# Kernel tuning notes

Measured on AMD Instinct MI355X. Metric: run time of the kernel, lower is better.

The kernel has to match this reference:

```python
import jax
import jax.numpy as jnp
from jax import lax
import numpy as np

D_MODEL = 1024
BATCH = 4
SEQ = 4096
DEPTH = 2

GRID_W = 64
CTX_LEN = 256

A_HEADS = 4
A_DK = 128
A_DV = 128
A_CHUNK = 64
LB_TINY = 1e-30
B_HEADS = 8
B_KV_HEADS = 2
B_GROUP = B_HEADS // B_KV_HEADS
B_HD = 64
B_QBLOCK = 128
ROPE_THETA = 10000.0
C_HEADS = 8
C_HD = 64
WIN_R = 8
WIN_C = 16

BRANCH_W = 512
N_BRANCH = 3
FFN_HIDDEN = ((8 * D_MODEL + 3 * 256 - 1) // (3 * 256)) * 256
EPS = 1e-6

SPLITS = (A_HEADS * A_DK, A_HEADS * A_DK, A_HEADS * A_DK, A_HEADS * A_DV, A_HEADS * A_DV,
          B_HEADS * B_HD, B_KV_HEADS * B_HD, B_KV_HEADS * B_HD,
          C_HEADS * C_HD, C_HEADS * C_HD, C_HEADS * C_HD,
          N_BRANCH * D_MODEL)
IN_WIDTH = sum(SPLITS)


def rmsnorm(x, w):
    xf = x.astype(jnp.float32)
    y = xf * lax.rsqrt(jnp.mean(xf * xf, axis=-1, keepdims=True) + EPS)
    return (y * w.astype(jnp.float32)).astype(x.dtype)


def project(u, w):
    return jnp.split(u @ w, np.cumsum(SPLITS)[:-1].tolist(), axis=-1)


def to_heads(a, h):
    bn, t, _ = a.shape
    return a.reshape(bn, t, h, -1).transpose(0, 2, 1, 3)


def merge_heads(o):
    bn, h, t, hd = o.shape
    return o.transpose(0, 2, 1, 3).reshape(bn, t, h * hd)


def merge_gqa_heads(o):
    bn, kv, g, t, hd = o.shape
    return o.transpose(0, 3, 1, 2, 4).reshape(bn, t, kv * g * hd)


def hgrn2_forget(z, lb):
    zf = z.astype(jnp.float32)
    lb = lb.astype(jnp.float32)
    log_f = jnp.logaddexp(jnp.log(lb + LB_TINY), jnp.log1p(-lb) + jax.nn.log_sigmoid(zf))
    k = (1.0 - lb) * jax.nn.sigmoid(-zf)
    return log_f, k


def hgrn2_prep(aq, af_f, af_b, ai, lb):
    q = to_heads(aq.astype(jnp.float32), A_HEADS) * (A_DK ** -0.5)
    lf_f, k_f = hgrn2_forget(af_f, lb[0])
    lf_b, k_b = hgrn2_forget(af_b, lb[1])
    v = to_heads(ai.astype(jnp.float32), A_HEADS)
    return (q, to_heads(lf_f, A_HEADS), to_heads(k_f, A_HEADS),
            to_heads(lf_b, A_HEADS), to_heads(k_b, A_HEADS), v)


def gla_chunked(q, k, v, log_f, s0):
    bn, h, t, dk = q.shape
    dv = v.shape[-1]
    n = t // A_CHUNK

    def chunks(a):
        return jnp.moveaxis(a.reshape(bn, h, n, A_CHUNK, a.shape[-1]), 2, 0)

    tri = jnp.tril(jnp.ones((A_CHUNK, A_CHUNK), dtype=bool))

    def step(s, inp):
        qc, kc, vc, gc = inp
        b = jnp.cumsum(gc, axis=2)
        bl = b[:, :, -1:, :]
        o_inter = jnp.einsum('bhtk,bhkv->bhtv', qc * jnp.exp(b), s)
        diff = b[:, :, :, None, :] - b[:, :, None, :, :]
        decay = jnp.where(tri[:, :, None], jnp.exp(jnp.minimum(diff, 0.0)), 0.0)
        scores = jnp.einsum('bhtsk,bhsk->bhts', qc[:, :, :, None, :] * decay, kc)
        o_intra = jnp.einsum('bhts,bhsv->bhtv', scores, vc)
        s_new = jnp.exp(bl[:, :, 0, :])[..., None] * s + jnp.einsum('bhsk,bhsv->bhkv', kc * jnp.exp(bl - b), vc)
        return s_new, o_inter + o_intra

    s_fin, o = lax.scan(step, s0, (chunks(q), chunks(k), chunks(v), chunks(log_f)))
    o = jnp.moveaxis(o, 0, 2).reshape(bn, h, t, dv)
    return o, s_fin


def hgrn2_bidir(q, lf_f, k_f, lf_b, k_b, v, s_f0, s_b0):
    o_f, s_f = gla_chunked(q, k_f, v, lf_f, s_f0)
    flip = lambda a: jnp.flip(a, axis=2)
    o_b, s_b = gla_chunked(flip(q), flip(k_b), flip(v), flip(lf_b), s_b0)
    return o_f + flip(o_b), s_f, s_b


def hgrn2_readout(o, og, gn):
    bn, h, t, dv = o.shape
    g = og.reshape(bn, t, h, dv).astype(jnp.float32)
    y = rmsnorm(o.transpose(0, 2, 1, 3), gn) * jax.nn.silu(g)
    return y.reshape(bn, t, h * dv).astype(og.dtype)


def axial_rope(t):
    pos = jnp.arange(t)
    row = (pos // GRID_W).astype(jnp.float32)
    col = (pos % GRID_W).astype(jnp.float32)
    n = B_HD // 4
    inv = ROPE_THETA ** (-jnp.arange(n, dtype=jnp.float32) / n)
    ang = jnp.concatenate([row[:, None] * inv, col[:, None] * inv], axis=-1)
    return jnp.cos(ang), jnp.sin(ang)


def apply_rope(x, cos, sin):
    bn, t, h, hd = x.shape
    xp = x.astype(jnp.float32).reshape(bn, t, h, hd // 2, 2)
    x1, x2 = xp[..., 0], xp[..., 1]
    cs = cos[None, :, None, :]
    sn = sin[None, :, None, :]
    out = jnp.stack([x1 * cs - x2 * sn, x1 * sn + x2 * cs], axis=-1).reshape(bn, t, h, hd)
    return out.astype(x.dtype)


def gqa_prep(bq, bk, bv, qn, kn, rope):
    bn, t, _ = bq.shape
    q = rmsnorm(bq.reshape(bn, t, B_HEADS, B_HD), qn)
    k = rmsnorm(bk.reshape(bn, t, B_KV_HEADS, B_HD), kn)
    if rope is not None:
        q = apply_rope(q, rope[0], rope[1])
        k = apply_rope(k, rope[0], rope[1])
    q = q.reshape(bn, t, B_KV_HEADS, B_GROUP, B_HD).transpose(0, 2, 3, 1, 4)
    k = k.transpose(0, 2, 1, 3)
    v = bv.reshape(bn, t, B_KV_HEADS, B_HD).transpose(0, 2, 1, 3)
    return q, k, v


def softmax_attend(q, k, v):
    s = jnp.einsum('bngqd,bnkd->bngqk', q, k).astype(jnp.float32) * (q.shape[-1] ** -0.5)
    p = jax.nn.softmax(s, axis=-1).astype(v.dtype)
    return jnp.einsum('bngqk,bnkd->bngqd', p, v)


def gqa_latent(q, k, v):
    bn, kv, g, t, hd = q.shape
    nb = t // B_QBLOCK
    qb = jnp.moveaxis(q.reshape(bn, kv, g, nb, B_QBLOCK, hd), 3, 0)
    ob = lax.map(lambda qi: softmax_attend(qi, k, v), qb)
    return jnp.moveaxis(ob, 0, 3).reshape(bn, kv, g, t, hd)


def nat_prep(cq, ck, cv, qn, kn):
    bn, t, _ = cq.shape
    q = rmsnorm(cq.reshape(bn, t, C_HEADS, C_HD), qn).transpose(0, 2, 1, 3)
    k = rmsnorm(ck.reshape(bn, t, C_HEADS, C_HD), kn).transpose(0, 2, 1, 3)
    v = cv.reshape(bn, t, C_HEADS, C_HD).transpose(0, 2, 1, 3)
    return q, k, v


def neighborhood_latent(q, k, v, kc, vc, bias_tab):
    bn, h, t, hd = q.shape
    rows = t // GRID_W
    kr = min(WIN_R, rows)
    nw = kr * WIN_C
    col = jnp.arange(GRID_W)
    c0 = jnp.clip(col - WIN_C // 2, 0, GRID_W - WIN_C)
    win_cols = c0[:, None] + jnp.arange(WIN_C)
    dc = win_cols - col[:, None] + (WIN_C - 1)
    bias_tab = bias_tab.astype(jnp.float32)
    scale = hd ** -0.5

    def row_block(r):
        r0 = jnp.clip(r - kr // 2, 0, rows - kr)
        win_rows = r0 + jnp.arange(kr)
        idx = (win_rows[None, :, None] * GRID_W + win_cols[:, None, :]).reshape(GRID_W, nw)
        dr = win_rows - r + (WIN_R - 1)
        bias = bias_tab[:, dr[None, :, None], dc[:, None, :]].reshape(h, GRID_W, nw)
        qr = lax.dynamic_slice_in_dim(q, r * GRID_W, GRID_W, axis=2)
        kg = k[:, :, idx, :]
        vg = v[:, :, idx, :]
        s_win = jnp.einsum('bhqd,bhqkd->bhqk', qr, kg).astype(jnp.float32) * scale + bias
        s_ctx = jnp.einsum('bhqd,bhcd->bhqc', qr, kc).astype(jnp.float32) * scale
        p = jax.nn.softmax(jnp.concatenate([s_win, s_ctx], axis=-1), axis=-1).astype(v.dtype)
        return (jnp.einsum('bhqk,bhqkd->bhqd', p[..., :nw], vg)
                + jnp.einsum('bhqc,bhcd->bhqd', p[..., nw:], vc))

    out = lax.map(row_block, jnp.arange(rows))
    return jnp.moveaxis(out, 0, 2).reshape(bn, h, t, hd)


def merge_branches(ya, yb, yc, gates, w_br, w_o):
    bn, t, _ = ya.shape
    y = jnp.stack([ya, yb, yc], axis=2)
    proj = jnp.einsum('btkw,kwd->btkd', y, w_br)
    g = jax.nn.sigmoid(gates.reshape(bn, t, N_BRANCH, -1))
    return jnp.sum(g * proj, axis=2) @ w_o


def swiglu(h, w_gu, w_d):
    a, b = jnp.split(h @ w_gu, 2, axis=-1)
    return (jax.nn.silu(a) * b) @ w_d


def setup_inputs(seed: int = 0) -> dict:
    key = jax.random.key(seed)
    ks = jax.random.split(key, 20)
    nrm = jax.random.normal
    d = D_MODEL
    f32 = jnp.float32
    return {
        'x': nrm(ks[0], (BATCH, SEQ, d), f32),
        'c': nrm(ks[1], (BATCH, d), f32),
        'ctx': nrm(ks[2], (BATCH, CTX_LEN, d), f32),
        'c_ctx': nrm(ks[3], (d,), f32),
        'w_mod': nrm(ks[4], (DEPTH, d, 6 * d), f32) * (0.5 * d ** -0.5),
        'b_mod': nrm(ks[5], (DEPTH, 6 * d), f32) * 0.02,
        'norm_mix': 1.0 + 0.1 * nrm(ks[6], (DEPTH, d), f32),
        'norm_ffn': 1.0 + 0.1 * nrm(ks[7], (DEPTH, d), f32),
        'w_in': nrm(ks[8], (DEPTH, d, IN_WIDTH), f32) * d ** -0.5,
        'lb_raw': nrm(ks[9], (DEPTH, 2, A_HEADS * A_DK), f32),
        'gn_a': 1.0 + 0.1 * nrm(ks[10], (DEPTH, A_DV), f32),
        'qn_b': 1.0 + 0.1 * nrm(ks[11], (DEPTH, B_HD), f32),
        'kn_b': 1.0 + 0.1 * nrm(ks[12], (DEPTH, B_HD), f32),
        'qn_c': 1.0 + 0.1 * nrm(ks[13], (DEPTH, C_HD), f32),
        'kn_c': 1.0 + 0.1 * nrm(ks[14], (DEPTH, C_HD), f32),
        'rel_bias': 0.5 * nrm(ks[15], (DEPTH, C_HEADS, 2 * WIN_R - 1, 2 * WIN_C - 1), f32),
        'w_branch': nrm(ks[16], (DEPTH, N_BRANCH, BRANCH_W, d), f32) * BRANCH_W ** -0.5,
        'w_out': nrm(ks[17], (DEPTH, d, d), f32) * d ** -0.5,
        'w_gate_up': nrm(ks[18], (DEPTH, d, 2 * FFN_HIDDEN), f32) * d ** -0.5,
        'w_down': nrm(ks[19], (DEPTH, FFN_HIDDEN, d), f32) * FFN_HIDDEN ** -0.5,
    }


def reference(x, c, ctx, c_ctx, w_mod, b_mod, norm_mix, norm_ffn, w_in, lb_raw, gn_a,
              qn_b, kn_b, qn_c, kn_c, rel_bias, w_branch, w_out, w_gate_up, w_down):
    bn, t, _ = x.shape
    rope = axial_rope(t)
    lbp = jax.nn.softmax(lb_raw.astype(jnp.float32), axis=0)
    lb_all = jnp.clip(jnp.cumsum(lbp, axis=0) - lbp[:1], 0.0, 1.0 - 1e-6)
    s_zero = jnp.zeros((bn, A_HEADS, A_DK, A_DV), jnp.float32)
    xc = ctx
    for l in range(DEPTH):
        ctx_next = l < DEPTH - 1
        mod = (jax.nn.silu(c) @ w_mod[l] + b_mod[l])[:, None, :]
        mod_c = jax.nn.silu(c_ctx) @ w_mod[l] + b_mod[l]
        sh1, sc1, g1, sh2, sc2, g2 = jnp.split(mod, 6, axis=-1)
        csh1, csc1, cg1, csh2, csc2, cg2 = jnp.split(mod_c, 6, axis=-1)
        u = rmsnorm(x, norm_mix[l]) * (1.0 + sc1) + sh1
        uc = rmsnorm(xc, norm_mix[l]) * (1.0 + csc1) + csh1
        aq, af_f, af_b, ai, ag, bq, bk, bv, cq, ck, cv, gt = project(u, w_in[l])
        caq, caf_f, caf_b, cai, cag, cbq, cbk, cbv, ccq, cck, ccv, cgt = project(uc, w_in[l])

        o_a_ctx, s_f, s_b = hgrn2_bidir(*hgrn2_prep(caq, caf_f, caf_b, cai, lb_all[l]), s_zero, s_zero)
        o_a, _, _ = hgrn2_bidir(*hgrn2_prep(aq, af_f, af_b, ai, lb_all[l]), s_f, s_b)
        ya = hgrn2_readout(o_a, ag, gn_a[l])

        qb, kb, vb = gqa_prep(bq, bk, bv, qn_b[l], kn_b[l], rope)
        qbc, kbc, vbc = gqa_prep(cbq, cbk, cbv, qn_b[l], kn_b[l], None)
        yb = merge_gqa_heads(gqa_latent(qb, jnp.concatenate([kb, kbc], axis=2),
# ... rest of the reference not shown
```

## Files before the change

kernel.hip:

```cpp
#include <hip/hip_runtime.h>
#include <hip/hip_cooperative_groups.h>
#include <cstdio>
namespace cg = cooperative_groups;

typedef short bf16x8 __attribute__((ext_vector_type(8)));
typedef short s16x4 __attribute__((ext_vector_type(4)));
typedef float f32x16 __attribute__((ext_vector_type(16)));
typedef float f32x2 __attribute__((ext_vector_type(2)));
typedef __bf16 bf16x2_t __attribute__((ext_vector_type(2)));
typedef unsigned short bf16_t;
#define DI __device__ __forceinline__
#define MFMA(a, b, c) __builtin_amdgcn_mfma_f32_32x32x16_bf16((a), (b), (c), 0, 0, 0)

constexpr int D = 1024, NB = 4, SEQ = 4096, CL = 256, PT = 4352, NT = NB * PT;
constexpr int INW = 7936, INW2 = 8448, PW = 5376, FH = 2816, GU = 5632;
constexpr float EPS = 1e-6f;

constexpr size_t SZ512 = (size_t)NT * 512 * 2;
constexpr size_t SZ128 = (size_t)NT * 128 * 2;
constexpr size_t O_WIN = 0;
constexpr size_t O_WBR = O_WIN + (size_t)INW2 * D * 2;
constexpr size_t O_WOUT = O_WBR + (size_t)3 * D * 512 * 2;
constexpr size_t O_WGU = O_WOUT + (size_t)D * D * 2;
constexpr size_t O_WD = O_WGU + (size_t)GU * D * 2;
constexpr size_t O_UO = O_WD + (size_t)D * FH * 2;
constexpr size_t O_P = O_UO + (size_t)NT * 1024 * 2;
constexpr size_t O_QHF = O_P;
constexpr size_t O_KTF = O_QHF + SZ512;
constexpr size_t O_QHB = O_KTF + SZ512;
constexpr size_t O_KTB = O_QHB + SZ512;
constexpr size_t O_VA = O_KTB + SZ512;
constexpr size_t O_OG = O_VA + SZ512;
constexpr size_t O_BQ = O_OG + SZ512;
constexpr size_t O_CQ = O_BQ + SZ512;
constexpr size_t O_CK = O_CQ + SZ512;
constexpr size_t O_CVT = O_CK + SZ512;
constexpr size_t O_BK = O_CVT + SZ512;
constexpr size_t O_BVT = O_BK + SZ128;
constexpr size_t O_EBL = O_BVT + SZ128;
constexpr size_t O_XC = O_EBL + (size_t)2 * (NT / 32) * 512 * 4;
constexpr size_t O_MOD = O_XC + (size_t)NB * CL * D * 4;
constexpr size_t O_ROPE = O_MOD + (size_t)2 * 5 * 6144 * 4;
constexpr size_t O_CTR = O_ROPE + 64 * 16 * 2 * 4;
constexpr size_t O_BAR = O_CTR + (64 + 4 * 4096) * 4;
constexpr size_t WS_END = O_BAR + 16384;
constexpr size_t O_M = O_QHB;
constexpr size_t O_ACT = O_P;

constexpr int LDS_BYTES = 73728;
constexpr int LSTR = 72;

struct Params {
  const float* x; const float* c; const float* ctx; const float* c_ctx; const float* w_mod; const float* b_mod;
  const float* norm_mix; const float* norm_ffn; const float* w_in; const float* lb_raw; const float* gn_a;
  const float* qn_b; const float* kn_b; const float* qn_c; const float* kn_c; const float* rel_bias;
  const float* w_branch; const float* w_out; const float* w_gate_up; const float* w_down;
  float* out; unsigned char* ws;
};


typedef const unsigned long long __attribute__((address_space(4))) karg_t;
DI unsigned long long karg(int i) { return *(volatile karg_t*)((karg_t*)__builtin_amdgcn_kernarg_segment_ptr() + i); }
DI int tid_() { int t = threadIdx.x; asm volatile("" : "+v"(t)); return t; }
DI unsigned pack2(float a, float b) {
  f32x2 v = {a, b};
  bf16x2_t r = __builtin_convertvector(v, bf16x2_t);
  return __builtin_bit_cast(unsigned, r);
}
// ... 106 lines not shown
    GEMM_STEP(c0, c1, d0, d1, GT_FRAGS(a0, a1, b0, b1, 3), *(uint4*)(da_ + 32 * LSTR) = S##a1, *(uint4*)(db_ + 32 * LSTR) = S##b1) \
    GEMM_STEP(e0, e1, f0, f1, , *(uint4*)(da_ + 64 * LSTR) = S##a2, *(uint4*)(db_ + 64 * LSTR) = S##b2) \
    GEMM_STEP(a0, a1, b0, b1, , *(uint4*)(da_ + 96 * LSTR) = S##a3, *(uint4*)(db_ + 96 * LSTR) = S##b3) }
  const int nk = K >> 6;
  const int fo = (lane & 31) * LSTR + (lane >> 5) * 8;
  GT_LOAD(p, 0)
  GT_LOAD(q, 64)
  GT_STORE(p, 0)
  __syncthreads();
  for (int kt = 0; kt < nk; kt += 2) {
    GT_LOAD(p, min(kt + 2, nk - 1) * 64)
    GT_COMPUTE(0, q, 1)
    __syncthreads();
    GT_LOAD(q, min(kt + 3, nk - 1) * 64)
    GT_COMPUTE(1, p, 0)
    __syncthreads();
  }
}
DI void zero_acc(f32x16 (&acc)[2][2]) {
#pragma unroll
  for (int i = 0; i < 2; ++i)
#pragma unroll
    for (int j = 0; j < 2; ++j)
#pragma unroll
      for (int r = 0; r < 16; ++r) acc[i][j][r] = 0.f;
}

DI void cvt_tile(const float* __restrict__ src, int ldsrc, int k0, int scol0a, int scol0b, bf16_t* __restrict__ dst, int K, int n0,
                 unsigned char* smem) {
  float* t = (float*)smem;
  const int tid = tid_();
  {
    const int kk = tid >> 4, c4 = (tid & 15) * 4;
    const int sc = (c4 < 32) ? (scol0a + c4) : (scol0b + c4 - 32);
#pragma unroll
    for (int i = 0; i < 4; ++i) {
      const int k = kk + i * 16;
      float4 v = *(const float4*)(src + (size_t)(k0 + k) * ldsrc + sc);
      t[k * 65 + c4 + 0] = v.x; t[k * 65 + c4 + 1] = v.y; t[k * 65 + c4 + 2] = v.z; t[k * 65 + c4 + 3] = v.w;
    }
  }
  __syncthreads();
  {
    const int n = tid >> 2, kq = (tid & 3) * 16;
    unsigned o[8];
#pragma unroll
    for (int j = 0; j < 8; ++j) o[j] = pack2(t[(kq + 2 * j) * 65 + n], t[(kq + 2 * j + 1) * 65 + n]);
    bf16_t* d = dst + (size_t)(n0 + n) * K + k0 + kq;
    *(uint4*)d = make_uint4(o[0], o[1], o[2], o[3]);
    *(uint4*)(d + 8) = make_uint4(o[4], o[5], o[6], o[7]);
  }
  __syncthreads();
}
constexpr int CVT_ITEMS = 2112 + 384 + 256 + 1408 + 704;
DI void cvt_item(const Params& p, int l, int it, unsigned char* smem) {
  unsigned char* ws = ((unsigned char*)(__attribute__((address_space(1))) unsigned char*)karg(21));
  if (it < 2112) {
    const int kt = it & 15, nt = it >> 4;
    int ca, cb;
    if (nt < 16) { ca = 32 * nt; cb = 512 + 32 * nt; }
    else if (nt < 32) { ca = 32 * (nt - 16); cb = 1024 + 32 * (nt - 16); }
    else { ca = 64 * (nt - 32) + 1536; cb = ca + 32; }
    cvt_tile(((const float*)(const __attribute__((address_space(1))) float*)karg(8)) + (size_t)l * D * INW, INW, kt * 64, ca, cb, (bf16_t*)(ws + O_WIN), D, nt * 64, smem);
    return;
  }
  it -= 2112;
  if (it < 384) {
    const int kb = it / 128, r = it % 128, kt = r & 7, nt = r >> 3;
    cvt_tile(((const float*)(const __attribute__((address_space(1))) float*)karg(16)) + ((size_t)l * 3 + kb) * 512 * D, D, kt * 64, nt * 64, nt * 64 + 32, (bf16_t*)(ws + O_WBR) + (size_t)kb * D * 512, 512, nt * 64, smem);
    return;
  }
  it -= 384;
  if (it < 256) {
    const int kt = it & 15, nt = it >> 4;
    cvt_tile(((const float*)(const __attribute__((address_space(1))) float*)karg(17)) + (size_t)l * D * D, D, kt * 64, nt * 64, nt * 64 + 32, (bf16_t*)(ws + O_WOUT), D, nt * 64, smem);
    return;
  }
  it -= 256;
  if (it < 1408) {
    const int kt = it & 15, nt = it >> 4;
    const int tile = nt >> 1, wn = nt & 1;
    const int hid = tile * 64 + wn * 32;
    cvt_tile(((const float*)(const __attribute__((address_space(1))) float*)karg(18)) + (size_t)l * D * GU, GU, kt * 64, hid, FH + hid, (bf16_t*)(ws + O_WGU), D, nt * 64, smem);
    return;
  }
  it -= 1408;
  {
    const int kt = it % 44, nt = it / 44;
    cvt_tile(((const float*)(const __attribute__((address_space(1))) float*)karg(19)) + (size_t)l * FH * D, D, kt * 64, nt * 64, nt * 64 + 32, (bf16_t*)(ws + O_WD), FH, nt * 64, smem);
  }
}
DI void mod_item(const Params& p, int it, unsigned char* smem) {
  float* sc = (float*)smem;
  float* red = sc + 5 * 1024;
  const int tid = tid_();
  const int l = it / 192, cb = it % 192;
  for (int i = tid; i < 5 * 1024; i += 256) {
    const int r = i >> 10, k = i & 1023;
    const float v = (r < 4) ? ((const float*)(const __attribute__((address_space(1))) float*)karg(1))[r * 1024 + k] : ((const float*)(const __attribute__((address_space(1))) float*)karg(3))[k];
    sc[i] = siluf_(v);
  }
  __syncthreads();
  const int c = tid & 31, kg = tid >> 5;
  const int col = cb * 32 + c;
  const float* w = ((const float*)(const __attribute__((address_space(1))) float*)karg(4)) + (size_t)l * D * 6144 + col;
  float a0 = 0, a1 = 0, a2 = 0, a3 = 0, a4 = 0;
#pragma unroll 8
  for (int k = kg * 128; k < kg * 128 + 128; ++k) {
    const float wv = w[(size_t)k * 6144];
    a0 += sc[k] * wv; a1 += sc[1024 + k] * wv; a2 += sc[2048 + k] * wv; a3 += sc[3072 + k] * wv; a4 += sc[4096 + k] * wv;
  }
  red[(kg * 5 + 0) * 32 + c] = a0; red[(kg * 5 + 1) * 32 + c] = a1; red[(kg * 5 + 2) * 32 + c] = a2;
  red[(kg * 5 + 3) * 32 + c] = a3; red[(kg * 5 + 4) * 32 + c] = a4;
  __syncthreads();
  if (tid < 160) {
    const int r = tid >> 5, cc = tid & 31;
    float s = 0;
#pragma unroll
    for (int g = 0; g < 8; ++g) s += red[(g * 5 + r) * 32 + cc];
    const int colo = cb * 32 + cc;
    float* modf = (float*)(((unsigned char*)(__attribute__((address_space(1))) unsigned char*)karg(21)) + O_MOD);
    modf[((size_t)l * 5 + r) * 6144 + colo] = s + ((const float*)(const __attribute__((address_space(1))) float*)karg(5))[l * 6144 + colo];
  }
  __syncthreads();
}

DI const float* xrow_ptr(const Params& p, int l, int stage, int row) {
  const int b = row / PT, q = row % PT;
  if (q < CL) {
    const size_t o = ((size_t)b * CL + q) * D;
    return (l == 0 && stage == 0) ? ((const float*)(const __attribute__((address_space(1))) float*)karg(2)) + o : (const float*)(((unsigned char*)(__attribute__((address_space(1))) unsigned char*)karg(21)) + O_XC) + o;
  }
  const size_t o = ((size_t)b * SEQ + (q - CL)) * D;
  return (l == 0 && stage == 0) ? ((const float*)(const __attribute__((address_space(1))) float*)karg(0)) + o : ((float*)(__attribute__((address_space(1))) float*)karg(20)) + o;
}
DI void norm_row(const Params& p, int l, int stage, int row, const float* __restrict__ nw, int shoff, int scoff) {
  const int lane = tid_() & 63;
  const float* xr = xrow_ptr(p, l, stage, row);
  const int b = row / PT, q = row % PT;
  const float* modf = (const float*)(((unsigned char*)(__attribute__((address_space(1))) unsigned char*)karg(21)) + O_MOD) + ((size_t)l * 5 + (q < CL ? 4 : b)) * 6144;
  float4 v[4];
  float ss = 0.f;
#pragma unroll
  for (int i = 0; i < 4; ++i) {
    v[i] = *(const float4*)(xr + i * 256 + lane * 4);
    ss += v[i].x * v[i].x + v[i].y * v[i].y + v[i].z * v[i].z + v[i].w * v[i].w;
  }
#pragma unroll
  for (int m = 1; m < 64; m <<= 1) ss += shx(ss, m);
  const float rs = rsqrtf(ss * (1.f / 1024.f) + EPS);
  bf16_t* dst = (bf16_t*)(((unsigned char*)(__attribute__((address_space(1))) unsigned char*)karg(21)) + O_UO) + (size_t)row * 1024;
#pragma unroll
  for (int i = 0; i < 4; ++i) {
    const int k = i * 256 + lane * 4;
    const float4 wv = *(const float4*)(nw + k);
    const float4 sc = *(const float4*)(modf + scoff + k);
    const float4 sh = *(const float4*)(modf + shoff + k);
    const float y0 = v[i].x * rs * wv.x * (1.f + sc.x) + sh.x;
    const float y1 = v[i].y * rs * wv.y * (1.f + sc.y) + sh.y;
    const float y2 = v[i].z * rs * wv.z * (1.f + sc.z) + sh.z;
    const float y3 = v[i].w * rs * wv.w * (1.f + sc.w) + sh.w;
    *(uint2*)(dst + k) = make_uint2(pack2(y0, y1), pack2(y2, y3));
  }
}

DI void store4T(bf16_t* base, float a, float b, float c, float d) { *(uint2*)base = make_uint2(pack2(a, b), pack2(c, d)); }

DI void inproj_epilogue(const Params& p, int l, f32x16 (&acc)[2][2], int m0w, int n0w) {
  unsigned char* ws = ((unsigned char*)(__attribute__((address_space(1))) unsigned char*)karg(21));
  const int lane = tid_() & 63, ln = lane & 31, h = lane >> 5;
  if (n0w < 2048) {
    const int dir = n0w >> 10, ch = ((n0w & 1023) >> 6) * 32 + ln;
    float lb = 0.f;
    if (l == 1) {
      const float* lbr = ((const float*)(const __attribute__((address_space(1))) float*)karg(9));
      lb = fminf(sigmoidf_(lbr[(2 + dir) * 512 + ch] - lbr[dir * 512 + ch]), 1.f - 1e-6f);
    }
    bf16_t* qd = (bf16_t*)(ws + (dir ? O_QHB : O_QHF));
    bf16_t* kd = (bf16_t*)(ws + (dir ? O_KTB : O_KTF));
    float* ebl = (float*)(ws + O_EBL) + (size_t)dir * (NT / 32) * 512;
#pragma unroll
    for (int i = 0; i < 2; ++i) {
      const int r0 = m0w + i * 32;
      float kk[16], g2[16], gs[4], gp[4];
#pragma unroll
      for (int r = 0; r < 16; ++r) {
        kk[r] = (1.f - lb) * sigmoidf_(-acc[i][1][r]);
        g2[r] = __log2f(fmaxf(1.f - kk[r], 1e-30f));
      }
#pragma unroll
      for (int rg = 0; rg < 4; ++rg) { gs[rg] = (g2[rg * 4] + g2[rg * 4 + 1]) + (g2[rg * 4 + 2] + g2[rg * 4 + 3]); gp[rg] = shx(gs[rg], 32); }
      const float total = ((gs[0] + gp[0]) + (gs[1] + gp[1])) + ((gs[2] + gp[2]) + (gs[3] + gp[3]));
      float pre = 0.f;
#pragma unroll
      for (int rg = 0; rg < 4; ++rg) {
        float run = pre + (h ? gp[rg] : 0.f);
#pragma unroll
        for (int i4 = 0; i4 < 4; ++i4) {
          const int r = rg * 4 + i4;
          run += g2[r];
          const float bj = dir ? (total - run + g2[r]) : run;
          const size_t o = (size_t)(r0 + rg * 8 + h * 4 + i4) * 512 + ch;
          qd[o] = tobf(acc[i][0][r] * 0.08838834764831845f * __builtin_amdgcn_exp2f(bj));
          kd[o] = tobf(kk[r] * __builtin_amdgcn_exp2f(fminf(-bj, 115.f)));
        }
        pre += gs[rg] + gp[rg];
      }
      if (h == 0) ebl[(size_t)(r0 >> 5) * 512 + ch] = __builtin_amdgcn_exp2f(total);
    }
    return;
  }
  if (n0w < 2560) {
    bf16_t* vt = (bf16_t*)(ws + O_VA);
#pragma unroll
    for (int i = 0; i < 2; ++i)
#pragma unroll
      for (int rg = 0; rg < 4; ++rg) {
        const int row = m0w + i * 32 + rg * 8 + h * 4;
        const int b = row / PT, q = row % PT;
#pragma unroll
        for (int j = 0; j < 2; ++j) {
          const int ch = (n0w & 511) + j * 32 + ln;
          store4T(vt + ((size_t)b * 512 + ch) * PT + q, acc[i][j][rg * 4 + 0], acc[i][j][rg * 4 + 1], acc[i][j][rg * 4 + 2], acc[i][j][rg * 4 + 3]);
        }
      }
    return;
  }
  if (n0w < 3072) {
    bf16_t* dst = (bf16_t*)(ws + O_OG);
    const int cg0 = n0w & 511;
#pragma unroll
    for (int j = 0; j < 2; ++j)
#pragma unroll
      for (int i = 0; i < 2; ++i)
#pragma unroll
        for (int r = 0; r < 16; ++r) {
          const int row = m0w + i * 32 + (r >> 2) * 8 + h * 4 + (r & 3);
          dst[(size_t)row * 512 + cg0 + j * 32 + ln] = tobf(acc[i][j][r]);
        }
    return;
  }
  n0w -= 512;
  int kind, head;
  if (n0w < 3072) { kind = 0; head = (n0w - 2560) >> 6; }
  else if (n0w < 3200) { kind = 1; head = (n0w - 3072) >> 6; }
  else if (n0w < 3328) { kind = 2; head = (n0w - 3200) >> 6; }
  else if (n0w < 3840) { kind = 3; head = (n0w - 3328) >> 6; }
  else if (n0w < 4352) { kind = 4; head = (n0w - 3840) >> 6; }
  else { kind = 5; head = (n0w - 4352) >> 6; }
  if (kind == 2 || kind == 5) {
    bf16_t* vt = (bf16_t*)(ws + (kind == 2 ? O_BVT : O_CVT));
    const int nch = (kind == 2) ? 128 : 512;
#pragma unroll
    for (int i = 0; i < 2; ++i)
#pragma unroll
      for (int rg = 0; rg < 4; ++rg) {
        const int row = m0w + i * 32 + rg * 8 + h * 4;
        const int b = row / PT, q = row % PT;
#pragma unroll
        for (int j = 0; j < 2; ++j) {
          const int ch = head * 64 + j * 32 + ln;
          store4T(vt + ((size_t)b * nch + ch) * PT + q, acc[i][j][rg * 4 + 0], acc[i][j][rg * 4 + 1], acc[i][j][rg * 4 + 2], acc[i][j][rg * 4 + 3]);
        }
      }
    return;
  }
  const float* nwp = (kind == 0 ? ((const float*)(const __attribute__((address_space(1))) float*)karg(11)) : kind == 1 ? ((const float*)(const __attribute__((address_space(1))) float*)karg(12)) : kind == 3 ? ((const float*)(const __attribute__((address_space(1))) float*)karg(13)) : ((const float*)(const __attribute__((address_space(1))) float*)karg(14))) + l * 64;
  const float nw0 = nwp[ln], nw1 = nwp[32 + ln];
  const float qscale = (kind == 0 || kind == 3) ? 0.125f * 1.4426950408889634f : 1.f;
  const bool rope = (kind <= 1);
  const float* ropet = (const float*)(ws + O_ROPE);
  bf16_t* dst; int dstride;
  if (kind == 0) { dst = (bf16_t*)(ws + O_BQ); dstride = 512; }
  else if (kind == 1) { dst = (bf16_t*)(ws + O_BK); dstride = 128; }
  else if (kind == 3) { dst = (bf16_t*)(ws + O_CQ); dstride = 512; }
  else { dst = (bf16_t*)(ws + O_CK); dstride = 512; }
#pragma unroll
  for (int i = 0; i < 2; ++i)
#pragma unroll
    for (int r = 0; r < 16; ++r) {
      const int row = m0w + i * 32 + (r >> 2) * 8 + h * 4 + (r & 3);
      float v0 = acc[i][0][r], v1 = acc[i][1][r];
      float ss = v0 * v0 + v1 * v1;
      ss += shx(ss, 1); ss += shx(ss, 2); ss += shx(ss, 4); ss += shx(ss, 8); ss += shx(ss, 16);
      const float rs = rsqrtf(ss * (1.f / 64.f) + EPS);
      v0 = v0 * rs * nw0; v1 = v1 * rs * nw1;
      if (rope) {
        const int q = row % PT;
        const float p0 = shx(v0, 1), p1 = shx(v1, 1);
        if (q >= CL) {
          const int t = q - CL, gr = t >> 6, gc = t & 63;
          const int fj = ln >> 1;
          const float2 cs0 = *(const float2*)(ropet + (gr * 16 + fj) * 2);
          const float2 cs1 = *(const float2*)(ropet + (gc * 16 + fj) * 2);
          if (ln & 1) { v0 = p0 * cs0.y + v0 * cs0.x; v1 = p1 * cs1.y + v1 * cs1.x; }
          else { v0 = v0 * cs0.x - p0 * cs0.y; v1 = v1 * cs1.x - p1 * cs1.y; }
        }
      }
      dst[(size_t)row * dstride + head * 64 + ln] = tobf(v0 * qscale);
      dst[(size_t)row * dstride + head * 64 + 32 + ln] = tobf(v1 * qscale);
    }
}

DI void inproj_epilogue_tr(int l, f32x16 (&acc)[2][2], int m0w, int n0w) {
  unsigned char* ws = ((unsigned char*)(__attribute__((address_space(1))) unsigned char*)karg(21));
  const int lane = tid_() & 63, ln = lane & 31, h = lane >> 5;
  if (n0w < 3072) {
    bf16_t* dst = (bf16_t*)(ws + O_OG);
#pragma unroll
    for (int i = 0; i < 2; ++i) {
      bf16_t* dr = dst + (size_t)(m0w + i * 32 + ln) * 512 + (n0w & 511) + h * 4;
#pragma unroll
      for (int j = 0; j < 2; ++j)
#pragma unroll
        for (int rg = 0; rg < 4; ++rg)
          *(uint2*)(dr + j * 32 + rg * 8) = make_uint2(pack2(acc[i][j][rg * 4 + 0], acc[i][j][rg * 4 + 1]), pack2(acc[i][j][rg * 4 + 2], acc[i][j][rg * 4 + 3]));
    }
    return;
  }
  n0w -= 512;
  int kind, head;
  if (n0w < 3072) { kind = 0; head = (n0w - 2560) >> 6; }
  else if (n0w < 3200) { kind = 1; head = (n0w - 3072) >> 6; }
  else if (n0w < 3840) { kind = 3; head = (n0w - 3328) >> 6; }
  else { kind = 4; head = (n0w - 3840) >> 6; }
  const float* nwp = ((const float*)(const __attribute__((address_space(1))) float*)karg(kind == 0 ? 11 : kind == 1 ? 12 : kind == 3 ? 13 : 14)) + l * 64;
  float4 wv[2][4];
#pragma unroll
  for (int j = 0; j < 2; ++j)
#pragma unroll
    for (int rg = 0; rg < 4; ++rg) wv[j][rg] = *(const float4*)(nwp + j * 32 + rg * 8 + h * 4);
  const float qscale = (kind == 0 || kind == 3) ? 0.125f * 1.4426950408889634f : 1.f;
  const bool rope = (kind <= 1);
  const float* ropet = (const float*)(ws + O_ROPE);
  bf16_t* dst; int dstride;
  if (kind == 0) { dst = (bf16_t*)(ws + O_BQ); dstride = 512; }
  else if (kind == 1) { dst = (bf16_t*)(ws + O_BK); dstride = 128; }
  else if (kind == 3) { dst = (bf16_t*)(ws + O_CQ); dstride = 512; }
  else { dst = (bf16_t*)(ws + O_CK); dstride = 512; }
#pragma unroll
  for (int i = 0; i < 2; ++i) {
    const int row = m0w + i * 32 + ln;
    float ss = 0.f;
#pragma unroll
    for (int j = 0; j < 2; ++j)
#pragma unroll
      for (int r = 0; r < 16; ++r) ss += acc[i][j][r] * acc[i][j][r];
    ss += shx(ss, 32);
    const float rs = rsqrtf(ss * (1.f / 64.f) + EPS);
    const int q = row % PT;
    const bool lat = (q >= CL);
    const int t = q - CL, gr = t >> 6, gc = t & 63;
    bf16_t* dr = dst + (size_t)row * dstride + head * 64 + h * 4;
#pragma unroll
    for (int j = 0; j < 2; ++j)
#pragma unroll
      for (int rg = 0; rg < 4; ++rg) {
        float v0 = acc[i][j][rg * 4 + 0] * rs * wv[j][rg].x, v1 = acc[i][j][rg * 4 + 1] * rs * wv[j][rg].y;
        float v2 = acc[i][j][rg * 4 + 2] * rs * wv[j][rg].z, v3 = acc[i][j][rg * 4 + 3] * rs * wv[j][rg].w;
        if (rope && lat) {
          const int pos = (j == 0) ? gr : gc;
          const float4 cs = *(const float4*)(ropet + (pos * 16 + rg * 4 + h * 2) * 2);
          const float a0 = v0 * cs.x - v1 * cs.y, a1 = v0 * cs.y + v1 * cs.x;
          const float a2 = v2 * cs.z - v3 * cs.w, a3 = v2 * cs.w + v3 * cs.z;
          v0 = a0; v1 = a1; v2 = a2; v3 = a3;
        }
        *(uint2*)(dr + j * 32 + rg * 8) = make_uint2(pack2(v0 * qscale, v1 * qscale), pack2(v2 * qscale, v3 * qscale));
      }
  }
}

constexpr int AQS = 136, ATS = 40;
constexpr int A_QH = 0, A_KT = A_QH + 32 * AQS * 2, A_KBT = A_KT + 32 * AQS * 2, A_VT = A_KBT + 128 * ATS * 2, A_EBL = A_VT + 128 * ATS * 2;
// ... 303 lines not shown
      a.q = (bf16_t*)(ws + O_CQ) + hd * 64;
      a.k = (const bf16_t*)(ws + O_CK) + hd * 64; a.kstride = 512;
      a.vt = (const bf16_t*)(ws + O_CVT) + ((size_t)b * 512 + hd * 64) * PT;
    }
    a.kbase_row = b * PT; a.qrow = b * PT + qb * 128 + w * 32;
    a.ntiles = 4; a.nwin = 4; a.win_p0 = 0;
    a.m0 = (kc == 0) ? attn_m0(11, 12, l) : attn_m0(13, 14, l);
    attn_run(a, smem);
  }
}

DI void readout_row(const Params& p, int l, int row) {
  const int lane = tid_() & 63;
  unsigned char* ws = ((unsigned char*)(__attribute__((address_space(1))) unsigned char*)karg(21));
  bf16_t* og = (bf16_t*)(ws + O_OG) + (size_t)row * 512;
  const uint4 f4 = *(const uint4*)((const bf16_t*)(ws + O_QHF) + (size_t)row * 512 + lane * 8);
  const uint4 b4 = *(const uint4*)((const bf16_t*)(ws + O_QHB) + (size_t)row * 512 + lane * 8);
  const uint4 g4 = *(const uint4*)(og + lane * 8);
  const unsigned ff[4] = {f4.x, f4.y, f4.z, f4.w}, bb[4] = {b4.x, b4.y, b4.z, b4.w}, gg[4] = {g4.x, g4.y, g4.z, g4.w};
  float o[8];
  float ss = 0.f;
#pragma unroll
  for (int i = 0; i < 4; ++i) {
    o[2 * i] = bflo(ff[i]) + bflo(bb[i]);
    o[2 * i + 1] = bfhi(ff[i]) + bfhi(bb[i]);
    ss += o[2 * i] * o[2 * i] + o[2 * i + 1] * o[2 * i + 1];
  }
  ss += shx(ss, 1); ss += shx(ss, 2); ss += shx(ss, 4); ss += shx(ss, 8);
  const float rs = rsqrtf(ss * (1.f / 128.f) + EPS);
  const float* gn = ((const float*)(const __attribute__((address_space(1))) float*)karg(10)) + l * 128 + (lane & 15) * 8;
  unsigned outp[4];
#pragma unroll
  for (int i = 0; i < 4; ++i) {
    const float g0 = bflo(gg[i]), g1 = bfhi(gg[i]);
    outp[i] = pack2(o[2 * i] * rs * gn[2 * i] * siluf_(g0), o[2 * i + 1] * rs * gn[2 * i + 1] * siluf_(g1));
  }
  *(uint4*)(og + lane * 8) = make_uint4(outp[0], outp[1], outp[2], outp[3]);
}

DI bool xcd_tile(int seq, int bid, int nblk, int MX, int NX, int& mt, int& nt) {
  const int per = nblk >> 3, li = bid >> 3, x = bid & 7;
  const int u = li + seq * per;
  if (u >= MX * NX) return false;
  const int FM = MX >> 3, fullsz = 8 * NX;
  int mgi, r, gm;
  if (u < FM * fullsz) { mgi = u / fullsz; r = u - mgi * fullsz; gm = 8; }
  else { mgi = FM; r = u - FM * fullsz; gm = MX & 7; }
  const int ngi = r / (gm * 8), r2 = r - ngi * gm * 8;
  const int nj = r2 / gm, mi = r2 - nj * gm;
  mt = x * MX + mgi * 8 + mi;
  nt = ngi * 8 + nj;
  return true;
}
DI int mtile_row0(int l, int mt) { return l == 0 ? mt * 128 : ((mt >> 5) * PT + CL + (mt & 31) * 128); }

#ifndef SKIPM
#define SKIPM 0
#endif
#ifdef PROBE_REP
__device__ const unsigned char PSEQ[] = {0, 1, 2, PROBE_R(2) 3, 4, 5, PROBE_R(5) 6, 7, 8, PROBE_R(8) 9, 10, 11, PROBE_R(11) 12, 13, 14, PROBE_R(14) 15, 16, 17, PROBE_R(17) 18};
#else
__device__ const unsigned char PSEQ[] = {0, 1, 2, 3, 4, 5, 6, 7, 8, 9, 10, 11, 12, 13, 14, 15, 16, 17, 18};
#endif
constexpr int NSEQ = sizeof(PSEQ);
#define OPAQUE_S(x) asm volatile("" : "+s"(x))
__global__ void __launch_bounds__(256, 2) fwd_megakernel(Params p) {
  extern __shared__ __attribute__((aligned(16))) unsigned char smem[];
  __shared__ __attribute__((aligned(16))) unsigned sh_words[8];
#define s_item (((int*)sh_words)[4])
#define s_key (((int*)sh_words)[5])
  cg::grid_group grid = cg::this_grid();
  const int nblk = gridDim.x, bid = blockIdx.x;
  if (threadIdx.x == 0) { sh_words[0] = 0u; sh_words[1] = 0u; sh_words[2] = 0u; sh_words[3] = 0u; }
  __syncthreads();
  (void)xcd_barrier_post((unsigned*)(((unsigned char*)(__attribute__((address_space(1))) unsigned char*)karg(21)) + O_BAR), (volatile LAS unsigned*)sh_words);

  for (int pi = 0; pi < NSEQ; ++pi) {
    const int ph = PSEQ[pi];
    const int tid = tid_(), lane = tid & 63, w = tid >> 6, wm = w >> 1, wn = w & 1;
    unsigned char* ws = ((unsigned char*)(__attribute__((address_space(1))) unsigned char*)karg(21));
    const int l = (ph - 1) / 9, k = (ph == 0) ? -1 : (ph - 1) % 9;
    const int nmt = (l == 0) ? 136 : 128;
    if (k == -1 && !(SKIPM & 1)) {
      int* ctr = (int*)(ws + O_CTR);
      for (int i = bid * 256 + tid; i < 64 + 4 * 4096; i += nblk * 256) ctr[i] = 0;
      if (bid == 1 || nblk == 1) {
        float* ropet = (float*)(ws + O_ROPE);
        for (int i = tid; i < 1024; i += 256) {
          const int pos = i >> 4, j = i & 15;
          const float inv = exp2f(-(float)j * (13.287712379549449f / 16.f));
          const float ang = (float)pos * inv;
          ropet[i * 2] = __cosf(ang); ropet[i * 2 + 1] = __sinf(ang);
        }
      }
      for (int it = bid; it < 384 + CVT_ITEMS; it += nblk) {
        if (it < 384) mod_item(p, it, smem); else cvt_item(p, 0, it - 384, smem);
      }
    } else if (k == 0 && !(SKIPM & 2)) {
      if (l == 1) for (int it = bid; it < CVT_ITEMS; it += nblk) cvt_item(p, 1, it, smem);
      for (int row = bid * 4 + w; row < NT; row += nblk * 4) norm_row(p, l, 0, row, ((const float*)(const __attribute__((address_space(1))) float*)karg(6)) + l * 1024, 0, 1024);
    } else if (k == 1 && !(SKIPM & 4)) {
      for (int sq = 0;; ++sq) {
        int mt, nt;
        if (!xcd_tile(sq, bid, nblk, 17, 42, mt, nt)) break;
        f32x16 acc[2][2];
        zero_acc(acc);
        const bool tr = (nt >= 20 && nt <= 37 && nt != 29);
        if (tr) {
          gemm_tile<true>((const bf16_t*)(ws + O_UO) + (size_t)mt * 128 * 1024, 1024, (const bf16_t*)(ws + O_WIN) + (size_t)nt * 128 * 1024, 1024, 1024, acc, smem);
          inproj_epilogue_tr(l, acc, mt * 128 + wm * 64, nt * 128 + wn * 64);
        } else {
          gemm_tile<false>((const bf16_t*)(ws + O_UO) + (size_t)mt * 128 * 1024, 1024, (const bf16_t*)(ws + O_WIN) + (size_t)nt * 128 * 1024, 1024, 1024, acc, smem);
          inproj_epilogue(p, l, acc, mt * 128 + wm * 64, nt * 128 + wn * 64);
        }
      }
    } else if (k == 2 && !(SKIPM & 8)) {
      int* ctr = (int*)(ws + O_CTR);
      const int nattn = N_B + N_C + (l == 0 ? N_CTX : 0);
      if (tid == 0) {
        const unsigned hw = __builtin_amdgcn_s_getreg(4 | (31 << 11));
        const unsigned xcc = __builtin_amdgcn_s_getreg(20 | (31 << 11));
        const int key = (int)(((xcc & 15u) << 8) | ((hw >> 8) & 255u));
        int* cuflag = ctr + 64 + 2 * 4096 + l * 4096 + key;
        const int r = atomicAdd(ctr + 64 + l * 4096 + key, 1);
        int item = -1;
        if (r == 0) {
          const int it = atomicAdd(ctr + l * 2 + 0, 1);
          if (it < N_A) { item = it; atomicExch(cuflag, 1); } else atomicExch(cuflag, 2);
        } else {
          for (int spin = 0; spin < (1 << 20); ++spin) {
            const int v = atomicAdd(cuflag, 0);
            if (v >= 2) break;
            __builtin_amdgcn_s_sleep(32);
          }
        }
        s_item = item; s_key = key;
      }
      __syncthreads();
      const int myitem = s_item, mykey = s_key;
      __syncthreads();
      if (myitem >= 0) {
        mixer_item(p, l, myitem, smem);
        __syncthreads();
        if (tid == 0) atomicExch(ctr + 64 + 2 * 4096 + l * 4096 + mykey, 3);
      }
      for (int pass = 0; pass < 2; ++pass) {
        const int q = 1 ^ pass;
        const int total = (q == 0) ? N_A : nattn;
        for (;;) {
          if (tid == 0) s_item = atomicAdd(ctr + l * 2 + q, 1);
          __syncthreads();
          const int it = s_item;
          __syncthreads();
          if (it >= total) break;
          mixer_item(p, l, q == 0 ? it : N_A + it, smem);
        }
      }
    } else if (k == 3 && !(SKIPM & 16)) {
      for (int i = bid * 4 + w; i < nmt * 128; i += nblk * 4) {
        const int row = (l == 0) ? i : ((i >> 12) * PT + CL + (i & 4095));
        readout_row(p, l, row);
      }
    } else if (k == 4 && !(SKIPM & 32)) {
      float4* msc = (float4*)(ws + O_CK) + (size_t)bid * 4096 + tid;
      for (int sq = 0;; ++sq) {
        int mt, nt;
// ... 171 lines not shown
```

Baseline: 2.985 ms.

## Drop duplicated q columns from in-projection weights and restrict layer-1 tiles to needed rows

The in-projection weight layout is repacked so the shared q columns are stored once instead of duplicated per direction. INW2 shrinks from 8448 to 7936, which cuts GEMM N-tiles and the weight conversion items. Each forward/backward tile now pairs gate columns with q or v, and the q values pass between warps through shared memory with a __syncthreads. A new layer-1 tile scheduler (xcd_tile_l1) computes only the context and tail row tiles it needs. This adds a block barrier inside the epilogue and makes the column mapping more intricate.

```diff
diff --git a/kernel.hip b/kernel.hip
--- a/kernel.hip
+++ b/kernel.hip
@@ -13,7 +13,7 @@
 #define MFMA(a, b, c) __builtin_amdgcn_mfma_f32_32x32x16_bf16((a), (b), (c), 0, 0, 0)
 
 constexpr int D = 1024, NB = 4, SEQ = 4096, CL = 256, PT = 4352, NT = NB * PT;
-constexpr int INW = 7936, INW2 = 8448, PW = 5376, FH = 2816, GU = 5632;
+constexpr int INW = 7936, INW2 = 7936, PW = 4864, FH = 2816, GU = 5632;
 constexpr float EPS = 1e-6f;
 
 constexpr size_t SZ512 = (size_t)NT * 512 * 2;
@@ -226,19 +226,18 @@
   }
   __syncthreads();
 }
-constexpr int CVT_ITEMS = 2112 + 384 + 256 + 1408 + 704;
+constexpr int CVT_ITEMS = 1984 + 384 + 256 + 1408 + 704;
 DI void cvt_item(const Params& p, int l, int it, unsigned char* smem) {
   unsigned char* ws = ((unsigned char*)(__attribute__((address_space(1))) unsigned char*)karg(21));
-  if (it < 2112) {
+  if (it < 1984) {
     const int kt = it & 15, nt = it >> 4;
     int ca, cb;
-    if (nt < 16) { ca = 32 * nt; cb = 512 + 32 * nt; }
-    else if (nt < 32) { ca = 32 * (nt - 16); cb = 1024 + 32 * (nt - 16); }
-    else { ca = 64 * (nt - 32) + 1536; cb = ca + 32; }
+    if (nt < 32) { const int T = nt >> 1; if (nt & 1) { ca = 1024 + 32 * T; cb = 1536 + 32 * T; } else { ca = 32 * T; cb = 512 + 32 * T; } }
+    else { ca = 64 * nt; cb = ca + 32; }
     cvt_tile(((const float*)(const __attribute__((address_space(1))) float*)karg(8)) + (size_t)l * D * INW, INW, kt * 64, ca, cb, (bf16_t*)(ws + O_WIN), D, nt * 64, smem);
     return;
   }
-  it -= 2112;
+  it -= 1984;
   if (it < 384) {
     const int kb = it / 128, r = it % 128, kt = r & 7, nt = r >> 3;
     cvt_tile(((const float*)(const __attribute__((address_space(1))) float*)karg(16)) + ((size_t)l * 3 + kb) * 512 * D, D, kt * 64, nt * 64, nt * 64 + 32, (bf16_t*)(ws + O_WBR) + (size_t)kb * D * 512, 512, nt * 64, smem);
@@ -340,11 +339,19 @@
 
 DI void store4T(bf16_t* base, float a, float b, float c, float d) { *(uint2*)base = make_uint2(pack2(a, b), pack2(c, d)); }
 
-DI void inproj_epilogue(const Params& p, int l, f32x16 (&acc)[2][2], int m0w, int n0w) {
+DI void inproj_epilogue(const Params& p, int l, f32x16 (&acc)[2][2], int m0w, int n0w, unsigned char* smem) {
   unsigned char* ws = ((unsigned char*)(__attribute__((address_space(1))) unsigned char*)karg(21));
   const int lane = tid_() & 63, ln = lane & 31, h = lane >> 5;
   if (n0w < 2048) {
-    const int dir = n0w >> 10, ch = ((n0w & 1023) >> 6) * 32 + ln;
+    const int wn = (n0w >> 6) & 1, wm = (m0w >> 6) & 1, dir = wn, ch = (n0w >> 7) * 32 + ln;
+    float* qx = (float*)(smem + 18432) + (size_t)wm * 32 * 64 + lane;
+    if (wn == 0) {
+#pragma unroll
+      for (int i = 0; i < 2; ++i)
+#pragma unroll
+        for (int r = 0; r < 16; ++r) qx[(i * 16 + r) * 64] = acc[i][0][r] * 0.08838834764831845f;
+    }
+    __syncthreads();
     float lb = 0.f;
     if (l == 1) {
       const float* lbr = ((const float*)(const __attribute__((address_space(1))) float*)karg(9));
@@ -359,7 +366,7 @@
       float kk[16], g2[16], gs[4], gp[4];
 #pragma unroll
       for (int r = 0; r < 16; ++r) {
-        kk[r] = (1.f - lb) * sigmoidf_(-acc[i][1][r]);
+        kk[r] = (1.f - lb) * sigmoidf_(-(wn ? acc[i][0][r] : acc[i][1][r]));
         g2[r] = __log2f(fmaxf(1.f - kk[r], 1e-30f));
       }
 #pragma unroll
@@ -375,46 +382,26 @@
           run += g2[r];
           const float bj = dir ? (total - run + g2[r]) : run;
           const size_t o = (size_t)(r0 + rg * 8 + h * 4 + i4) * 512 + ch;
-          qd[o] = tobf(acc[i][0][r] * 0.08838834764831845f * __builtin_amdgcn_exp2f(bj));
+          qd[o] = tobf(qx[(i * 16 + r) * 64] * __builtin_amdgcn_exp2f(bj));
           kd[o] = tobf(kk[r] * __builtin_amdgcn_exp2f(fminf(-bj, 115.f)));
         }
         pre += gs[rg] + gp[rg];
       }
       if (h == 0) ebl[(size_t)(r0 >> 5) * 512 + ch] = __builtin_amdgcn_exp2f(total);
     }
+    if (wn == 1) {
+      bf16_t* vt = (bf16_t*)(ws + O_VA);
+#pragma unroll
+      for (int i = 0; i < 2; ++i)
+#pragma unroll
+        for (int rg = 0; rg < 4; ++rg) {
+          const int row = m0w + i * 32 + rg * 8 + h * 4;
+          const int b = row / PT, q = row % PT;
+          store4T(vt + ((size_t)b * 512 + ch) * PT + q, acc[i][1][rg * 4 + 0], acc[i][1][rg * 4 + 1], acc[i][1][rg * 4 + 2], acc[i][1][rg * 4 + 3]);
+        }
+    }
     return;
   }
-  if (n0w < 2560) {
-    bf16_t* vt = (bf16_t*)(ws + O_VA);
-#pragma unroll
-    for (int i = 0; i < 2; ++i)
-#pragma unroll
-      for (int rg = 0; rg < 4; ++rg) {
-        const int row = m0w + i * 32 + rg * 8 + h * 4;
-        const int b = row / PT, q = row % PT;
-#pragma unroll
-        for (int j = 0; j < 2; ++j) {
-          const int ch = (n0w & 511) + j * 32 + ln;
-          store4T(vt + ((size_t)b * 512 + ch) * PT + q, acc[i][j][rg * 4 + 0], acc[i][j][rg * 4 + 1], acc[i][j][rg * 4 + 2], acc[i][j][rg * 4 + 3]);
-        }
-      }
-    return;
-  }
-  if (n0w < 3072) {
-    bf16_t* dst = (bf16_t*)(ws + O_OG);
-    const int cg0 = n0w & 511;
-#pragma unroll
-    for (int j = 0; j < 2; ++j)
-#pragma unroll
-      for (int i = 0; i < 2; ++i)
-#pragma unroll
-        for (int r = 0; r < 16; ++r) {
-          const int row = m0w + i * 32 + (r >> 2) * 8 + h * 4 + (r & 3);
-          dst[(size_t)row * 512 + cg0 + j * 32 + ln] = tobf(acc[i][j][r]);
-        }
-    return;
-  }
-  n0w -= 512;
   int kind, head;
   if (n0w < 3072) { kind = 0; head = (n0w - 2560) >> 6; }
   else if (n0w < 3200) { kind = 1; head = (n0w - 3072) >> 6; }
@@ -479,7 +466,7 @@
 DI void inproj_epilogue_tr(int l, f32x16 (&acc)[2][2], int m0w, int n0w) {
   unsigned char* ws = ((unsigned char*)(__attribute__((address_space(1))) unsigned char*)karg(21));
   const int lane = tid_() & 63, ln = lane & 31, h = lane >> 5;
-  if (n0w < 3072) {
+  if (n0w < 2560) {
     bf16_t* dst = (bf16_t*)(ws + O_OG);
 #pragma unroll
     for (int i = 0; i < 2; ++i) {
@@ -492,7 +479,6 @@
     }
     return;
   }
-  n0w -= 512;
   int kind, head;
   if (n0w < 3072) { kind = 0; head = (n0w - 2560) >> 6; }
   else if (n0w < 3200) { kind = 1; head = (n0w - 3072) >> 6; }
@@ -902,6 +888,25 @@
   nt = ngi * 8 + nj;
   return true;
 }
+DI bool xcd_tile_l1(int seq, int bid, int nblk, int& mt, int& nt) {
+  const int per = nblk >> 3, li = bid >> 3, x = bid & 7;
+  const int u = li + seq * per;
+  if (u >= 634) return false;
+  if (u < 608) {
+    const int fullsz = 8 * 38;
+    const int mgi = u / fullsz, r = u - mgi * fullsz;
+    const int ngi = r / 64, r2 = r - ngi * 64;
+    const int nj = r2 >> 3, mi = r2 & 7;
+    const int lat = x * 16 + mgi * 8 + mi;
+    mt = (lat >> 5) * 34 + 2 + (lat & 31);
+    nt = ngi * 8 + nj;
+  } else {
+    const int j = u - 608;
+    mt = (x >> 1) * 34 + (x & 1);
+    nt = (j < 16) ? j : (j < 18 ? 24 + (j - 16) : 30 + (j - 18));
+  }
+  return true;
+}
 DI int mtile_row0(int l, int mt) { return l == 0 ? mt * 128 : ((mt >> 5) * PT + CL + (mt & 31) * 128); }
 
 #ifndef SKIPM
@@ -952,16 +957,16 @@
     } else if (k == 1 && !(SKIPM & 4)) {
       for (int sq = 0;; ++sq) {
         int mt, nt;
-        if (!xcd_tile(sq, bid, nblk, 17, 42, mt, nt)) break;
+        if (l == 0 ? !xcd_tile(sq, bid, nblk, 17, 38, mt, nt) : !xcd_tile_l1(sq, bid, nblk, mt, nt)) break;
         f32x16 acc[2][2];
         zero_acc(acc);
-        const bool tr = (nt >= 20 && nt <= 37 && nt != 29);
+        const bool tr = (nt >= 16 && nt <= 33 && nt != 25);
         if (tr) {
           gemm_tile<true>((const bf16_t*)(ws + O_UO) + (size_t)mt * 128 * 1024, 1024, (const bf16_t*)(ws + O_WIN) + (size_t)nt * 128 * 1024, 1024, 1024, acc, smem);
           inproj_epilogue_tr(l, acc, mt * 128 + wm * 64, nt * 128 + wn * 64);
         } else {
           gemm_tile<false>((const bf16_t*)(ws + O_UO) + (size_t)mt * 128 * 1024, 1024, (const bf16_t*)(ws + O_WIN) + (size_t)nt * 128 * 1024, 1024, 1024, acc, smem);
-          inproj_epilogue(p, l, acc, mt * 128 + wm * 64, nt * 128 + wn * 64);
+          inproj_epilogue(p, l, acc, mt * 128 + wm * 64, nt * 128 + wn * 64, smem);
         }
       }
     } else if (k == 2 && !(SKIPM & 8)) {
```

Result: no change. 2.932 ms (-1.8%).
